# Kernel tuning notes

Measured on AMD Instinct MI355X. Metric: run time of the kernel, lower is better.

Reference implementation:

```python
"""Hybrid diffusion backbone block: 4 interleaved layers over a context prefix plus latent tokens.

Inputs:
  x      (BATCH, SEQ, D_MODEL)      noisy latent tokens (flattened GRID_W-wide latent grid)
  c      (BATCH, D_MODEL)           per-sample conditioning vector (timestep + pooled condition)
  ctx    (BATCH, CTX_LEN, D_MODEL)  context token sequence (un-noised prefix of the trunk)
  c_ctx  (D_MODEL,)                 learned conditioning vector used for context tokens
  plus all learned parameters (stacked per layer).
Output:
  (BATCH, SEQ, D_MODEL) latent stream after the final RMSNorm.

Layer l: macaron half SwiGLU FFN -> token mixer (l mod 2: 0 = grouped 2-D Fourier mixing,
1 = bidirectional chunkwise retention) -> macaron half SwiGLU FFN; each sub-layer is pre-RMSNorm,
adaLN modulated (shift / scale / gate) and added residually. Context tokens share all weights, are
modulated by c_ctx, and only read context; latent tokens read context through the retention states.
"""
import jax, jax.numpy as jnp
from jax import lax
import numpy as np

D_MODEL = 1024
BATCH = 2
SEQ = 16384
DEPTH = 4

CTX_LEN = 256
GRID_W = 64
N_MIXERS = 2
FFN_DIM = 2816
N_FOURIER_GROUPS = 4
FOURIER_GROUP_DIM = D_MODEL // N_FOURIER_GROUPS
RET_HEADS = 4
RET_QK_DIM = D_MODEL // RET_HEADS
RET_V_DIM = 2 * D_MODEL // RET_HEADS
RET_QK_TOTAL = RET_HEADS * RET_QK_DIM
RET_V_TOTAL = RET_HEADS * RET_V_DIM
RET_IN_DIM = 2 * RET_QK_TOTAL + 2 * RET_V_TOTAL
RET_CHUNK = 128
ROPE_BASE = 10000.0
N_MOD = 9
NORM_EPS = 1e-6
N_FOURIER_LAYERS = (DEPTH + N_MIXERS - 1) // N_MIXERS
N_RET_LAYERS = DEPTH // N_MIXERS


def rmsnorm(x, g):
    xf = x.astype(jnp.float32)
    y = xf * lax.rsqrt(jnp.mean(xf * xf, axis=-1, keepdims=True) + NORM_EPS)
    return (y * g.astype(jnp.float32)).astype(x.dtype)


def modulate(h, shift, scale):
    return h * (1 + scale) + shift


def swiglu(h, w_gate, w_up, w_down):
    return (jax.nn.silu(h @ w_gate) * (h @ w_up)) @ w_down


def fourier_mix(h):
    b, n, d = h.shape
    hg = h.reshape(b, n, N_FOURIER_GROUPS, FOURIER_GROUP_DIM).astype(jnp.float32)
    f = jnp.fft.fft2(hg, axes=(1, 3), norm="ortho").real
    return f.reshape(b, n, d).astype(h.dtype)


def fourier_layer(h_lat, h_ctx, w, bias):
    y_lat = fourier_mix(h_lat) @ w + bias
    y_ctx = None if h_ctx is None else fourier_mix(h_ctx) @ w + bias
    return y_lat, y_ctx


def axial_rope(n_tokens):
    rows = n_tokens // GRID_W
    row = jnp.repeat(jnp.arange(rows, dtype=jnp.float32), GRID_W)
    col = jnp.tile(jnp.arange(GRID_W, dtype=jnp.float32), rows)
    n_freq = RET_QK_DIM // 4
    inv_freq = ROPE_BASE ** (-jnp.arange(n_freq, dtype=jnp.float32) / n_freq)
    ang = jnp.concatenate([row[:, None] * inv_freq, col[:, None] * inv_freq], axis=-1)
    return jnp.cos(ang), jnp.sin(ang)


def apply_rope(t, cos, sin):
    t1, t2 = jnp.split(t, 2, axis=-1)
    cos = cos.astype(t.dtype)
    sin = sin.astype(t.dtype)
    return jnp.concatenate([t1 * cos - t2 * sin, t2 * cos + t1 * sin], axis=-1)


def ret_project(h, w_in):
    b, n, _ = h.shape
    p = h @ w_in
    q, k, v, g = jnp.split(p, [RET_QK_TOTAL, 2 * RET_QK_TOTAL, 2 * RET_QK_TOTAL + RET_V_TOTAL], axis=-1)
    q = q.reshape(b, n, RET_HEADS, RET_QK_DIM).transpose(0, 2, 1, 3)
    k = k.reshape(b, n, RET_HEADS, RET_QK_DIM).transpose(0, 2, 1, 3) * (RET_QK_DIM ** -0.5)
    v = v.reshape(b, n, RET_HEADS, RET_V_DIM).transpose(0, 2, 1, 3)
    return q, k, v, g


def retention_scan(q, k, v, lg, s0):
    """Chunkwise-recurrent retention in one direction.
    q, k: (B, H, N, dk); v: (B, H, N, dv); lg: (H,) log-decay (<0); s0: (B, H, dk, dv).
    Returns y (B, H, N, dv) and the final state (B, H, dk, dv)."""
    b, h, n, dk = q.shape
    dv = v.shape[-1]
    nc = n // RET_CHUNK
    dt = q.dtype
    pos = jnp.arange(RET_CHUNK, dtype=jnp.float32)
    diff = pos[:, None] - pos[None, :]
    intra = jnp.where(diff >= 0, jnp.exp(lg[:, None, None] * jnp.maximum(diff, 0.0)), 0.0).astype(dt)
    q_dec = jnp.exp(lg[:, None] * (pos + 1.0))[:, :, None].astype(dt)
    k_dec = jnp.exp(lg[:, None] * (RET_CHUNK - 1.0 - pos))[:, :, None].astype(dt)
    chunk_dec = jnp.exp(lg * RET_CHUNK)[:, None, None].astype(dt)

    def to_chunks(t):
        return jnp.moveaxis(t.reshape(b, h, nc, RET_CHUNK, t.shape[-1]), 2, 0)

    def step(s, qkv):
        qc, kc, vc = qkv
        scores = jnp.einsum('bhid,bhjd->bhij', qc, kc) * intra
        y = (jnp.einsum('bhij,bhje->bhie', scores, vc)
             + jnp.einsum('bhid,bhde->bhie', qc * q_dec, s))
        s = chunk_dec * s + jnp.einsum('bhjd,bhje->bhde', kc * k_dec, vc)
        return s, y

    s_final, y = lax.scan(step, s0, (to_chunks(q), to_chunks(k), to_chunks(v)))
    y = jnp.moveaxis(y, 0, 2).reshape(b, h, n, dv)
    return y, s_final


def bidirectional_retention(q, k, v, lg_fwd, lg_bwd, s_fwd, s_bwd):
    y_f, s_f = retention_scan(q, k, v, lg_fwd, s_fwd)
    y_b_rev, s_b = retention_scan(jnp.flip(q, 2), jnp.flip(k, 2), jnp.flip(v, 2), lg_bwd, s_bwd)
    return y_f + jnp.flip(y_b_rev, 2), s_f, s_b


def ret_output(y, g, w_out):
    b, h, n, dv = y.shape
    yf = y.astype(jnp.float32)
    mu = jnp.mean(yf, axis=-1, keepdims=True)
    var = jnp.mean(jnp.square(yf - mu), axis=-1, keepdims=True)
    yn = ((yf - mu) * lax.rsqrt(var + NORM_EPS)).astype(g.dtype)
    yn = yn.transpose(0, 2, 1, 3).reshape(b, n, h * dv)
    return (jax.nn.silu(g) * yn) @ w_out


def retention_layer(h_lat, h_ctx, w_in, w_out, decay, cos, sin, need_ctx_out):
    lg = -jnp.abs(decay.astype(jnp.float32))
    qc, kc, vc, gc = ret_project(h_ctx, w_in)
    zeros = jnp.zeros((h_ctx.shape[0], RET_HEADS, RET_QK_DIM, RET_V_DIM), vc.dtype)
    yc, s_f, s_b = bidirectional_retention(qc, kc, vc, lg[0], lg[1], zeros, zeros)
    ql, kl, vl, gl = ret_project(h_lat, w_in)
    ql = apply_rope(ql, cos, sin)
    kl = apply_rope(kl, cos, sin)
    yl, _, _ = bidirectional_retention(ql, kl, vl, lg[0], lg[1], s_f, s_b)
    y_lat = ret_output(yl, gl, w_out)
    y_ctx = ret_output(yc, gc, w_out) if need_ctx_out else None
    return y_lat, y_ctx


def setup_inputs(seed: int = 0) -> dict:
    key = jax.random.key(seed)
    ks = jax.random.split(key, 16)
    f32 = jnp.float32
    base_rate = -np.log(1.0 - 2.0 ** (-5.0 - np.arange(RET_HEADS, dtype=np.float32)))
    base_rate = jnp.asarray(base_rate, dtype=f32)
    return {
        "x": jax.random.normal(ks[0], (BATCH, SEQ, D_MODEL), f32),
        "c": jax.random.normal(ks[1], (BATCH, D_MODEL), f32),
        "ctx": jax.random.normal(ks[2], (BATCH, CTX_LEN, D_MODEL), f32),
        "c_ctx": jax.random.normal(ks[3], (D_MODEL,), f32),
        "ada_w": jax.random.normal(ks[4], (DEPTH, D_MODEL, N_MOD * D_MODEL), f32) * (0.5 * D_MODEL ** -0.5),
        "ada_b": jax.random.normal(ks[5], (DEPTH, N_MOD * D_MODEL), f32) * 0.01,
        "norm_g": 1.0 + 0.02 * jax.random.normal(ks[6], (DEPTH, 3, D_MODEL), f32),
        "final_g": 1.0 + 0.02 * jax.random.normal(ks[7], (D_MODEL,), f32),
        "ffn_w_gate": jax.random.normal(ks[8], (DEPTH, 2, D_MODEL, FFN_DIM), f32) * D_MODEL ** -0.5,
        "ffn_w_up": jax.random.normal(ks[9], (DEPTH, 2, D_MODEL, FFN_DIM), f32) * D_MODEL ** -0.5,
        "ffn_w_down": jax.random.normal(ks[10], (DEPTH, 2, FFN_DIM, D_MODEL), f32) * FFN_DIM ** -0.5,
        "four_w": jax.random.normal(ks[11], (N_FOURIER_LAYERS, D_MODEL, D_MODEL), f32) * D_MODEL ** -0.5,
        "four_b": jax.random.normal(ks[12], (N_FOURIER_LAYERS, D_MODEL), f32) * 0.01,
        "ret_w_in": jax.random.normal(ks[13], (N_RET_LAYERS, D_MODEL, RET_IN_DIM), f32) * D_MODEL ** -0.5,
        "ret_w_out": jax.random.normal(ks[14], (N_RET_LAYERS, RET_V_TOTAL, D_MODEL), f32) * RET_V_TOTAL ** -0.5,
        "ret_decay": base_rate * (1.0 + 0.05 * jax.random.normal(ks[15], (N_RET_LAYERS, 2, RET_HEADS), f32)),
    }


def reference(x, c, ctx, c_ctx, ada_w, ada_b, norm_g, final_g, ffn_w_gate, ffn_w_up, ffn_w_down,
              four_w, four_b, ret_w_in, ret_w_out, ret_decay):
    cos, sin = axial_rope(x.shape[1])
    silu_c = jax.nn.silu(c)
    silu_cc = jax.nn.silu(c_ctx)
    for l in range(DEPTH):
        last = l == DEPTH - 1
        mixer = l % N_MIXERS
        slot = l // N_MIXERS
        ctx_read = (not last) or (mixer == 1)
        m_lat = jnp.split((silu_c @ ada_w[l] + ada_b[l])[:, None, :], N_MOD, axis=-1)
        m_ctx = jnp.split(silu_cc @ ada_w[l] + ada_b[l], N_MOD, axis=-1)

        def half_ffn(t, m, j):
            h = modulate(rmsnorm(t, norm_g[l, j]), m[3 * j], m[3 * j + 1])
            return t + 0.5 * m[3 * j + 2] * swiglu(h, ffn_w_gate[l, j // 2], ffn_w_up[l, j // 2],
                                                  ffn_w_down[l, j // 2])

        x = half_ffn(x, m_lat, 0)
        if ctx_read:
            ctx = half_ffn(ctx, m_ctx, 0)

        h_lat = modulate(rmsnorm(x, norm_g[l, 1]), m_lat[3], m_lat[4])
        h_ctx = modulate(rmsnorm(ctx, norm_g[l, 1]), m_ctx[3], m_ctx[4]) if ctx_read else None
        if mixer == 0:
            y_lat, y_ctx = fourier_layer(h_lat, h_ctx, four_w[slot], four_b[slot])
        else:
            y_lat, y_ctx = retention_layer(h_lat, h_ctx, ret_w_in[slot], ret_w_out[slot], ret_decay[slot],
                                           cos, sin, not last)
        x = x + m_lat[5] * y_lat
        if not last:
            ctx = ctx + m_ctx[5] * y_ctx

        x = half_ffn(x, m_lat, 2)
        if not last:
            ctx = half_ffn(ctx, m_ctx, 2)
    return rmsnorm(x, final_g)
```

## Files before the change

### kernel.hip

```cpp
#include <hip/hip_runtime.h>
#include <hip/hip_cooperative_groups.h>
#include <cstdio>
namespace cg = cooperative_groups;

typedef _Float16 h16;
typedef __attribute__((ext_vector_type(8))) _Float16 h16x8;
typedef __attribute__((ext_vector_type(4))) _Float16 h16x4;
typedef __attribute__((ext_vector_type(4))) float f32x4;

#define NLAT 32768
#define NCTX 512
#define MT 33280
#define NMT 260
#define FF 2816
#define LDK 72

struct Params {
  const float *x, *c, *ctx, *c_ctx, *ada_w, *ada_b, *norm_g, *final_g, *wg, *wu, *wd, *four_w, *four_b, *rwi, *rwo, *rdec;
  float* out;
  char* ws;
};

constexpr size_t AL(size_t x) { return (x + 255) & ~size_t(255); }
constexpr size_t OFF_MODS = 0;
constexpr size_t OFF_D1 = OFF_MODS + AL(4 * 3 * 9216 * 4);
constexpr size_t OFF_D2 = OFF_D1 + AL(256 * 128 * 2);
constexpr size_t OFF_D3 = OFF_D2 + AL(256 * 256 * 2);
constexpr size_t OFF_TW = OFF_D3 + AL(512 * 256 * 2);
constexpr size_t OFF_ROPE = OFF_TW + AL(128 * 128 * 2 * 4);
constexpr size_t OFF_CTXX = OFF_ROPE + AL(256 * 64 * 2 * 4);
constexpr size_t OFF_GN = OFF_CTXX + AL(512 * 1024 * 4);
constexpr size_t OFF_WF = OFF_GN + AL(33280 * 4 * 2 * 4);
constexpr size_t OFF_WGU0 = OFF_WF + AL(2 * 1024 * 2048 * 2);
constexpr size_t OFF_WD0 = OFF_WGU0 + AL(5632 * 1024 * 2);
constexpr size_t OFF_WGU1 = OFF_WD0 + AL(1024 * 2816 * 2);
constexpr size_t OFF_WD1 = OFF_WGU1 + AL(5632 * 1024 * 2);
constexpr size_t OFF_WRI = OFF_WD1 + AL(1024 * 2816 * 2);
constexpr size_t OFF_WRO = OFF_WRI + AL(6144 * 1024 * 2);
constexpr size_t OFF_R0 = OFF_WRO + AL(1024 * 2048 * 2);
constexpr size_t SZ_Y = (size_t)33280 * 2048 * 2;
constexpr size_t OFF_ACT = OFF_R0;
constexpr size_t OFF_AP = OFF_R0;
constexpr size_t OFF_FH = OFF_R0 + SZ_Y;
constexpr size_t OFF_Q = OFF_R0;
constexpr size_t OFF_KT = OFF_Q + (size_t)33280 * 1024 * 2;
constexpr size_t OFF_VT = OFF_KT + (size_t)33280 * 1024 * 2;
#ifdef DIAG_YSRC
constexpr size_t OFF_Y1 = OFF_R0;
#else
constexpr size_t OFF_Y1 = OFF_R0 + 2 * SZ_Y;
#endif
constexpr size_t OFF_Y2 = OFF_R0 + 3 * SZ_Y;
constexpr size_t OFF_H = OFF_Y2;
constexpr size_t OFF_BAR = OFF_R0 + 4 * SZ_Y;
constexpr size_t WS_NEED = OFF_BAR + 16384;

#define SMEM_BYTES 73728
#define ROPE_INLINE 1
#define DIAG_SWAP 0

__device__ __forceinline__ float silu_f(float v) { return v / (1.f + __expf(-v)); }

#define LD_FOREACH(X) X(0, r0) X(1, r1) X(2, r2) X(3, r3) X(4, r4) X(5, r5) X(6, r6) X(7, r7)
template <int ROWS, bool SCALE>
struct LdRM {
  static constexpr int N = ROWS / 32;
  static constexpr bool kSwz = false;
  const h16* src; long ld; const float* ks; int k0;
  uint4 r0, r1, r2, r3, r4, r5, r6, r7;
  __device__ __forceinline__ void init(const h16* s, long l, const float* kscale = nullptr) { src = s; ld = l; ks = kscale; k0 = 0; }
  __device__ __forceinline__ void fetch(int kk0, int tid) {
    k0 = kk0;
#define X(i, R) if (i < N) { int v = tid + i * 256; int r = v >> 3, kv = v & 7; R = *(const uint4*)(src + (long)r * ld + kk0 + kv * 8); }
    LD_FOREACH(X)
#undef X
  }
  __device__ __forceinline__ void commit1(h16* s, int tid, int i, uint4 R) {
    int v = tid + i * 256; int r = v >> 3, kv = v & 7;
    if (SCALE) {
      h16x8 hv = __builtin_bit_cast(h16x8, R);
      h16x8 o;
#pragma unroll
      for (int e = 0; e < 8; ++e) o[e] = (h16)((float)hv[e] * ks[k0 + kv * 8 + e]);
      *(h16x8*)(s + r * LDK + kv * 8) = o;
    } else {
      *(uint4*)(s + r * LDK + kv * 8) = R;
    }
  }
  __device__ __forceinline__ void commit(h16* s, int tid) {
#define X(i, R) if (i < N) commit1(s, tid, i, R);
    LD_FOREACH(X)
#undef X
  }
  __device__ __forceinline__ const h16* slice(const h16* sdef, int) const { return sdef; }
  __device__ __forceinline__ int lds() const { return LDK; }
};

typedef __attribute__((ext_vector_type(2))) _Float16 h16x2;
template <int ROWS>
struct LdTR {
  static_assert(ROWS == 128, "LdTR is written for 128-row tiles");
  static constexpr bool kSwz = true;
  const h16* src; long ld;
  uint4 r0, r1, r2, r3;
  __device__ __forceinline__ void init(const h16* s, long l) { src = s; ld = l; }
  __device__ __forceinline__ void fetch(int kk0, int tid) {
    { int kp = tid >> 4, rv = tid & 15; const h16* p = src + (long)(kk0 + 2 * kp) * ld + rv * 8; r0 = *(const uint4*)p; r1 = *(const uint4*)(p + ld); }
    { int kp = (tid >> 4) + 16, rv = tid & 15; const h16* p = src + (long)(kk0 + 2 * kp) * ld + rv * 8; r2 = *(const uint4*)p; r3 = *(const uint4*)(p + ld); }
  }
  __device__ __forceinline__ void commit2(h16* s, int kp, int rv, uint4 A, uint4 B) {
    h16x8 ha = __builtin_bit_cast(h16x8, A), hb = __builtin_bit_cast(h16x8, B);
    const int k = 2 * kp;
    const int kpos = (((k >> 3) ^ (rv & 7)) << 3) | (k & 7);
#pragma unroll
    for (int e = 0; e < 8; ++e) { h16x2 pk = {ha[e], hb[e]}; *(h16x2*)(s + (rv * 8 + e) * LDK + kpos) = pk; }
  }
  __device__ __forceinline__ void commit(h16* s, int tid) {
    commit2(s, tid >> 4, tid & 15, r0, r1);
    commit2(s, (tid >> 4) + 16, tid & 15, r2, r3);
  }
  __device__ __forceinline__ const h16* slice(const h16* sdef, int) const { return sdef; }
  __device__ __forceinline__ int lds() const { return LDK; }
};

struct LdRes {
  static constexpr bool kSwz = false;
  const h16* base; int ld;
  __device__ __forceinline__ void fetch(int, int) {}
  __device__ __forceinline__ void commit(h16*, int) {}
  __device__ __forceinline__ const h16* slice(const h16*, int s) const { return base + s * 64; }
  __device__ __forceinline__ int lds() const { return ld; }
};

template <int WM, int WN, bool SWA = false, bool SWB = false>
__device__ __forceinline__ void mma64(f32x4 (&acc)[WM][WN], const h16* pa, int lda, const h16* pb, int ldb, int fr, int fq) {
  const int fx = fr >> 3;
#pragma unroll
  for (int ks = 0; ks < 2; ++ks) {
    h16x8 a[WM], b[WN];
#pragma unroll
    for (int m = 0; m < WM; ++m) a[m] = *(const h16x8*)(pa + (m * 16 + fr) * lda + (SWA ? (((ks * 4 + fq) ^ ((2 * m + fx) & 7)) * 8) : (ks * 32 + fq * 8)));
#pragma unroll
    for (int n = 0; n < WN; ++n) b[n] = *(const h16x8*)(pb + (n * 16 + fr) * ldb + (SWB ? (((ks * 4 + fq) ^ ((2 * n + fx) & 7)) * 8) : (ks * 32 + fq * 8)));

// ... 245 lines not shown
    }
  }
  return c;
}
__device__ __forceinline__ void conv_load(const ConvJob& c, int tid, float4& v0, float4& v1, float4& v2, float4& v3) {
  const float* s0 = c.src + (long)(c.k0 + (tid >> 4)) * c.src_ld + c.n0 + (tid & 15) * 4;
  v0 = *(const float4*)s0; v1 = *(const float4*)(s0 + 16 * c.src_ld); v2 = *(const float4*)(s0 + 32 * c.src_ld); v3 = *(const float4*)(s0 + 48 * c.src_ld);
}
__device__ __forceinline__ void conv_store(const ConvJob& c, float* tile, int tid, float4 v0, float4 v1, float4 v2, float4 v3) {
  {
    float* t = tile + (tid >> 4) * 65 + (tid & 15) * 4;
    t[0] = v0.x; t[1] = v0.y; t[2] = v0.z; t[3] = v0.w;
    t[16 * 65] = v1.x; t[16 * 65 + 1] = v1.y; t[16 * 65 + 2] = v1.z; t[16 * 65 + 3] = v1.w;
    t[32 * 65] = v2.x; t[32 * 65 + 1] = v2.y; t[32 * 65 + 2] = v2.z; t[32 * 65 + 3] = v2.w;
    t[48 * 65] = v3.x; t[48 * 65 + 1] = v3.y; t[48 * 65 + 2] = v3.z; t[48 * 65 + 3] = v3.w;
  }
  __syncthreads();
  int nn = tid >> 2, kq = (tid & 3) * 16;
  h16x8 o0, o1;
#pragma unroll
  for (int e = 0; e < 8; ++e) { o0[e] = (h16)tile[(kq + e) * 65 + nn]; o1[e] = (h16)tile[(kq + 8 + e) * 65 + nn]; }
  int drow = conv_map(c.mode, c.n0 + nn);
  h16* d = c.dst + (long)drow * c.dst_ld + c.k0 + kq;
  *(h16x8*)d = o0; *(h16x8*)(d + 8) = o1;
  __syncthreads();
}

__device__ __forceinline__ void phase_norm(const Params& p, int l, int j, bool first, int extra, char* smem, int tid) {
  const int wid = tid >> 6, lane = tid & 63;
  h16* H = (h16*)(p.ws + OFF_H);
  const float* g = p.norm_g + (l * 3 + j) * 1024;
  for (int row0 = (blockIdx.x * 4 + wid) * 4; row0 < MT; row0 += gridDim.x * 16) {
    float4 v[4][4]; float ss[4];
#pragma unroll
    for (int r = 0; r < 4; ++r) {
      const float* xr = res_src(p, first, row0 + r);
#pragma unroll
      for (int i = 0; i < 4; ++i) v[r][i] = ((const float4*)xr)[lane + 64 * i];
    }
#pragma unroll
    for (int r = 0; r < 4; ++r) {
      float a = 0.f;
#pragma unroll
      for (int i = 0; i < 4; ++i) a += v[r][i].x * v[r][i].x + v[r][i].y * v[r][i].y + v[r][i].z * v[r][i].z + v[r][i].w * v[r][i].w;
      ss[r] = rsqrtf(wave_sum(a, lane) * (1.f / 1024.f) + 1e-6f);
    }
    int s = modset(row0);
    const float* sh = mod_ptr(p, l, s, 3 * j);
    const float* sc = mod_ptr(p, l, s, 3 * j + 1);
#pragma unroll
    for (int i = 0; i < 4; ++i) {
      int c4 = lane + 64 * i;
      float4 gg = ((const float4*)g)[c4], s4 = ((const float4*)sh)[c4], c4v = ((const float4*)sc)[c4];
#pragma unroll
      for (int r = 0; r < 4; ++r) {
        h16x4 o;
        o[0] = (h16)(((v[r][i].x * ss[r]) * gg.x) * (1.f + c4v.x) + s4.x);
        o[1] = (h16)(((v[r][i].y * ss[r]) * gg.y) * (1.f + c4v.y) + s4.y);
        o[2] = (h16)(((v[r][i].z * ss[r]) * gg.z) * (1.f + c4v.z) + s4.z);
        o[3] = (h16)(((v[r][i].w * ss[r]) * gg.w) * (1.f + c4v.w) + s4.w);
        *(h16x4*)(H + (long)(row0 + r) * 1024 + c4 * 4) = o;
      }
    }
  }
  if (extra == 1) {
    float* tile = (float*)smem;
    const bool ret = (l & 1) == 1;
    const int njobs = 6 * 704 + (ret ? 2048 : 0);
    int job = blockIdx.x;
    float4 c0, c1, c2, c3;
    ConvJob cj;
    if (job < njobs) { cj = conv_decode(p, l, job); conv_load(cj, tid, c0, c1, c2, c3); }
    while (job < njobs) {
      const int nj = job + gridDim.x;
      float4 d0 = c0, d1 = c1, d2 = c2, d3 = c3;
      ConvJob cc = cj;
      if (nj < njobs) { cj = conv_decode(p, l, nj); conv_load(cj, tid, c0, c1, c2, c3); }
      conv_store(cc, tile, tid, d0, d1, d2, d3);
      job = nj;
    }
  } else if (extra == 2) {
    const h16* Y1 = (const h16*)(p.ws + OFF_Y1);
    float* gn = (float*)(p.ws + OFF_GN);
    for (int row0 = (blockIdx.x * 4 + wid) * 2; row0 < MT; row0 += gridDim.x * 8) {
      h16x8 hv[2][4];
#pragma unroll
      for (int r = 0; r < 2; ++r)
#pragma unroll
        for (int hh = 0; hh < 4; ++hh) hv[r][hh] = *(const h16x8*)(Y1 + (long)(row0 + r) * 2048 + hh * 512 + lane * 8);
#pragma unroll
      for (int r = 0; r < 2; ++r)
#pragma unroll
        for (int hh = 0; hh < 4; ++hh) {
          float f[8], s = 0.f;
#pragma unroll
          for (int e = 0; e < 8; ++e) { f[e] = (float)hv[r][hh][e]; s += f[e]; }
          s = wave_sum(s, lane);
          float mu = s * (1.f / 512.f), q = 0.f;
#pragma unroll
          for (int e = 0; e < 8; ++e) { float d = f[e] - mu; q += d * d; }
          q = wave_sum(q, lane);
          if (lane == 0) { int w = (row0 + r) * 4 + hh; gn[w * 2] = mu; gn[w * 2 + 1] = rsqrtf(q * (1.f / 512.f) + 1e-6f); }
        }
    }
  }
}

__device__ __forceinline__ void phase_g1(const Params& p, int f, char* smem, int tid) {
  h16* sA = (h16*)smem; h16* sB = sA + 128 * LDK;
  const int wid = tid >> 6, lane = tid & 63, fr = lane & 15, fq = lane >> 4, wr = wid >> 1, wc = wid & 1;
  const h16* H = (const h16*)(p.ws + OFF_H);
  const h16* W = (const h16*)(p.ws + (f == 0 ? OFF_WGU0 : OFF_WGU1));
  h16* act = (h16*)(p.ws + OFF_ACT);
  XcdWalk xw; xw.init();
  const int ng = xw.xcd & 3, mh = xw.xcd >> 2;
  Ld2 la, lb;
  int u = xw.li;
  if (u < 130 * 11) {
    la.init(W + (long)(ng * 11 + u % 11) * 128 * 1024, 1024, tid); lb.init(H + (long)(mh * 130 + u / 11) * 128 * 1024, 1024, tid);
    g2_prefetch(la, lb);
  }
  for (; u < 130 * 11; u += xw.nloc) {
    int mt = mh * 130 + u / 11, nt = ng * 11 + u % 11;
    f32x4 acc[4][4]; acc_zero<4, 4>(acc);
    gemm_stream2t<true>(acc, la, lb, 16, sA, tid);
    {
      int un = u + xw.nloc;
      if (un < 130 * 11) {
        la.init(W + (long)(ng * 11 + un % 11) * 128 * 1024, 1024, tid); lb.init(H + (long)(mh * 130 + un / 11) * 128 * 1024, 1024, tid);
        g2_prefetch(la, lb);
      }
    }
#pragma unroll
    for (int n = 0; n < 4; ++n) {
      long token = mt * 128 + wc * 64 + n * 16 + fr;
      h16* dst = act + token * FF + nt * 64 + fq * 4;
#pragma unroll
      for (int q = 0; q < 2; ++q) {
        h16x4 o;
#pragma unroll
        for (int j = 0; j < 4; ++j) o[j] = (h16)(silu_f(acc[2 * q][n][j]) * acc[2 * q + 1][n][j]);
        *(h16x4*)(dst + (wr * 2 + q) * 16) = o;
      }
    }
  }
}

__device__ __forceinline__ void phase_gemm_res(const Params& p, const h16* A, int K, const h16* B, int l, int gate_idx, float coef, const float* bias,
                               bool first, char* smem, int tid) {
  h16* sA = (h16*)smem;
  const int wid = tid >> 6, lane = tid & 63, fr = lane & 15, fq = lane >> 4, wr = wid >> 1, wc = wid & 1;
  XcdWalk xw; xw.init();
  const int ng = xw.xcd & 1, mq = xw.xcd >> 1;
  Ld2 la, lb;
  int u = xw.li;
  if (u < 256) {
    la.init(B + (long)(4 * ng + (u & 3)) * 128 * K, K, tid); lb.init(A + (long)(mq * 65 + (u >> 2)) * 128 * K, K, tid);
    g2_prefetch(la, lb);
  }
  for (; u < 256; u += xw.nloc) {
    int mt = mq * 65 + (u >> 2), nt = 4 * ng + (u & 3);
    f32x4 acc[4][4]; acc_zero<4, 4>(acc);
    gemm_stream2t<true>(acc, la, lb, K / 64, sA, tid);
    {
      int un = u + xw.nloc;
      if (un < 256) {
        la.init(B + (long)(4 * ng + (un & 3)) * 128 * K, K, tid); lb.init(A + (long)(mq * 65 + (un >> 2)) * 128 * K, K, tid);
        g2_prefetch(la, lb);
      }
    }
    int s = modset(mt * 128);
    const float* gate = mod_ptr(p, l, s, gate_idx);
#pragma unroll
    for (int n = 0; n < 4; ++n) {
      int row = mt * 128 + wc * 64 + n * 16 + fr;
      const float* xs = res_src(p, first, row);
      float* xd = res_dst(p, row);
#pragma unroll
      for (int m = 0; m < 4; ++m) {
        int col = nt * 128 + wr * 64 + m * 16 + fq * 4;
        float4 xv = *(const float4*)(xs + col), g4 = *(const float4*)(gate + col);
        float4 b4 = bias ? *(const float4*)(bias + col) : float4{0.f, 0.f, 0.f, 0.f};
        float4 o;
        o.x = xv.x + coef * g4.x * (acc[m][n][0] + b4.x);
        o.y = xv.y + coef * g4.y * (acc[m][n][1] + b4.y);
        o.z = xv.z + coef * g4.z * (acc[m][n][2] + b4.z);
        o.w = xv.w + coef * g4.w * (acc[m][n][3] + b4.w);
        *(float4*)(xd + col) = o;
      }
    }
  }
  {
    h16* qA = (h16*)smem; h16* qB = (h16*)(smem + 18432);
    const int tid2 = ((wr * 2 + wc) << 6) | (fq << 4) | fr;
    const int w4 = wr * 2 + wc;
    for (int v = xw.li; v < 16; v += xw.nloc) {
      int uu = 256 + (v >> 2), qr = v & 3;
      int mt = mq * 65 + (uu >> 2), nt = 4 * ng + (uu & 3);
      f32x4 acc[2][2]; acc_zero<2, 2>(acc);
      LdRM<128, false> lw; lw.init(B + (long)nt * 128 * K, K);
      LdRM<32, false> lx; lx.init(A + ((long)mt * 128 + qr * 32) * K, K);
      gemm_stream<2, 2, 4, 1>(acc, lw, lx, K / 64, qA, qB, tid2);
      int s = modset(mt * 128);
      const float* gate = mod_ptr(p, l, s, gate_idx);
#pragma unroll
      for (int n = 0; n < 2; ++n) {
        int row = mt * 128 + qr * 32 + n * 16 + fr;
        const float* xs = res_src(p, first, row);
        float* xd = res_dst(p, row);
#pragma unroll
        for (int m = 0; m < 2; ++m) {
          int col = nt * 128 + w4 * 32 + m * 16 + fq * 4;
          float4 xv = *(const float4*)(xs + col), g4 = *(const float4*)(gate + col);
          float4 b4 = bias ? *(const float4*)(bias + col) : float4{0.f, 0.f, 0.f, 0.f};
          float4 o;
          o.x = xv.x + coef * g4.x * (acc[m][n][0] + b4.x);
          o.y = xv.y + coef * g4.y * (acc[m][n][1] + b4.y);
          o.z = xv.z + coef * g4.z * (acc[m][n][2] + b4.z);
          o.w = xv.w + coef * g4.w * (acc[m][n][3] + b4.w);
          *(float4*)(xd + col) = o;
        }
      }
    }
  }
}

__device__ __forceinline__ void phase_s1(const Params& p, char* smem, int tid) {
  h16* sA = (h16*)smem; h16* sB = sA + 128 * LDK;
  const int wid = tid >> 6, lane = tid & 63, fr = lane & 15, fq = lane >> 4, wr = wid >> 1, wc = wid & 1;
  const h16* H = (const h16*)(p.ws + OFF_H);
  h16* AP = (h16*)(p.ws + OFF_AP); h16* FH = (h16*)(p.ws + OFF_FH);
  const float* TW = (const float*)(p.ws + OFF_TW);
  for (int job = blockIdx.x; job < 4096 + 64; job += gridDim.x) {
    f32x4 acc[4][4]; acc_zero<4, 4>(acc);
    if (job < 4096) {
      int mtile = job & 1, ct = (job >> 1) & 7, n2 = (job >> 4) & 127, b = job >> 11;
      LdRM<128, false> la; la.init((const h16*)(p.ws + OFF_D1) + mtile * 128 * 128, 128);
      LdTR<128> lb; lb.init(H + ((long)(b * 16384 + n2) * 1024 + ct * 128), 128 * 1024);
      gemm_stream<4, 4, 2, 2>(acc, la, lb, 2, sA, sB, tid);
#pragma unroll
      for (int m = 0; m < 4; ++m)
#pragma unroll
        for (int jp = 0; jp < 2; ++jp) {
          int row = mtile * 128 + wr * 64 + m * 16 + fq * 4 + 2 * jp; int k1 = row >> 1;
          float c = TW[(k1 * 128 + n2) * 2], s = TW[(k1 * 128 + n2) * 2 + 1];
          h16* d = AP + ((long)(b * 128 + k1) * 256 + 2 * n2) * 1024 + ct * 128 + wc * 64 + fr;
#pragma unroll
          for (int n = 0; n < 4; ++n) {
            float ar = acc[m][n][2 * jp], ai = acc[m][n][2 * jp + 1];
            d[n * 16] = (h16)(ar * c + ai * s);
            d[1024 + n * 16] = (h16)(ai * c - ar * s);
          }
        }
    } else {
      int jc = job - 4096; int mtile = jc & 3, ct = (jc >> 2) & 7, b = jc >> 5;
      LdRM<128, false> la; la.init((const h16*)(p.ws + OFF_D3) + mtile * 128 * 256, 256);
      LdTR<128> lb; lb.init(H + ((long)(NLAT + b * 256) * 1024 + ct * 128), 1024);
      gemm_stream<4, 4, 2, 2>(acc, la, lb, 4, sA, sB, tid);
#pragma unroll
      for (int m = 0; m < 4; ++m)
#pragma unroll
        for (int j = 0; j < 4; ++j) {
          int row = mtile * 128 + wr * 64 + m * 16 + fq * 4 + j; int k = row >> 1, c = row & 1;
          h16* d = FH + (long)(NLAT + b * 256 + k) * 2048 + c * 1024 + ct * 128 + wc * 64 + fr;
#pragma unroll
          for (int n = 0; n < 4; ++n) d[n * 16] = (h16)acc[m][n][j];
        }
    }
  }
}
// ... 278 lines not shown
#pragma unroll
          for (int jj = 0; jj < 4; ++jj) {
            int d = dbase + n * 16 - m * 16 - jj;
            float w = d == 0 ? 2.f : __expf((d > 0 ? lgf : lgb) * fabsf((float)d));
            hv[jj] = (h16)(acc[m][n][jj] * w);
          }
          *(h16x4*)(sP + i * 136 + j0) = hv;
        }
    }
    __syncthreads();
#pragma unroll 1
    for (int dvt = 0; dvt < 4; ++dvt) {
      f32x4 y[4][4]; acc_zero<4, 4>(y);
      LdRM<128, false> vb; vb.init(Vt + ((long)(cgk * 4 + hh) * 512 + dvt * 128) * 128, 128);
      LdRes pb; pb.base = sP; pb.ld = 136;
      gemm_stream<4, 4, 2, 2>(y, vb, pb, 2, sB2, sA, tid);
#pragma unroll
      for (int n = 0; n < 4; ++n) {
        long row = cgk * 128 + wc * 64 + n * 16 + fr;
        long base = row * 2048 + hh * 512 + dvt * 128 + wr * 64 + fq * 4;
#pragma unroll
        for (int m = 0; m < 4; ++m) {
          long idx = base + m * 16;
          h16x4 y1 = *(const h16x4*)(Y1 + idx), y2 = *(const h16x4*)(Y2 + idx), o;
#pragma unroll
          for (int j = 0; j < 4; ++j) o[j] = (h16)(y[m][n][j] + (float)y1[j] + (float)y2[j]);
          *(h16x4*)(Y1 + idx) = o;
        }
        asm volatile("" ::: "memory");
      }
    }
  }
}

__device__ __forceinline__ void phase_r5(const Params& p, char* smem, int tid) {
  h16* sA = (h16*)smem; h16* sB = sA + 128 * LDK;
  const int wid = tid >> 6, lane = tid & 63, fr = lane & 15, fq = lane >> 4, wr = wid >> 1, wc = wid & 1;
  const h16* H = (const h16*)(p.ws + OFF_H);
  const h16* W = (const h16*)(p.ws + OFF_WRI) + (long)4096 * 1024;
  h16* Y1 = (h16*)(p.ws + OFF_Y1);
  const float* gn = (const float*)(p.ws + OFF_GN);
  XcdWalk xw; xw.init();
  Ld2 la, lb;
  int u = xw.li;
  if (u < NMT * 2) {
    la.init(W + (long)(xw.xcd * 2 + (u & 1)) * 128 * 1024, 1024, tid); lb.init(H + (long)(u >> 1) * 128 * 1024, 1024, tid);
    g2_prefetch(la, lb);
  }
  for (; u < NMT * 2; u += xw.nloc) {
    int mt = u >> 1, nt = xw.xcd * 2 + (u & 1);
    f32x4 acc[4][4]; acc_zero<4, 4>(acc);
    gemm_stream2t<true>(acc, la, lb, 16, sA, tid);
    {
      int un = u + xw.nloc;
      if (un < NMT * 2) {
        la.init(W + (long)(xw.xcd * 2 + (un & 1)) * 128 * 1024, 1024, tid); lb.init(H + (long)(un >> 1) * 128 * 1024, 1024, tid);
        g2_prefetch(la, lb);
      }
    }
    int hh = nt >> 2;
#pragma unroll
    for (int n = 0; n < 4; ++n) {
      long row = mt * 128 + wc * 64 + n * 16 + fr;
      float mu = gn[(row * 4 + hh) * 2], rs = gn[(row * 4 + hh) * 2 + 1];
      h16* yp = Y1 + row * 2048 + nt * 128 + wr * 64 + fq * 4;
#pragma unroll
      for (int m = 0; m < 4; ++m) {
        h16x4 yv = *(const h16x4*)(yp + m * 16);
        h16x4 o;
#pragma unroll
        for (int j = 0; j < 4; ++j) {
          float yn = (float)(h16)(((float)yv[j] - mu) * rs);
          o[j] = (h16)(silu_f(acc[m][n][j]) * yn);
        }
        *(h16x4*)(yp + m * 16) = o;
      }
      asm volatile("" ::: "memory");
    }
  }
}

__device__ __forceinline__ void phase_final(const Params& p, int tid) {
  const int wid = tid >> 6, lane = tid & 63;
  for (int row0 = (blockIdx.x * 4 + wid) * 4; row0 < NLAT; row0 += gridDim.x * 16) {
    float4 v[4][4]; float rr[4];
#pragma unroll
    for (int r = 0; r < 4; ++r) {
      const float* xr = p.out + (long)(row0 + r) * 1024;
#pragma unroll
      for (int i = 0; i < 4; ++i) v[r][i] = ((const float4*)xr)[lane + 64 * i];
    }
#pragma unroll
    for (int r = 0; r < 4; ++r) {
      float a = 0.f;
#pragma unroll
      for (int i = 0; i < 4; ++i) a += v[r][i].x * v[r][i].x + v[r][i].y * v[r][i].y + v[r][i].z * v[r][i].z + v[r][i].w * v[r][i].w;
      rr[r] = rsqrtf(wave_sum(a, lane) * (1.f / 1024.f) + 1e-6f);
    }
#pragma unroll
    for (int i = 0; i < 4; ++i) {
      int c4 = lane + 64 * i;
      float4 gg = ((const float4*)p.final_g)[c4];
#pragma unroll
      for (int r = 0; r < 4; ++r) {
        float4 o; o.x = (v[r][i].x * rr[r]) * gg.x; o.y = (v[r][i].y * rr[r]) * gg.y; o.z = (v[r][i].z * rr[r]) * gg.z; o.w = (v[r][i].w * rr[r]) * gg.w;
        ((float4*)(p.out + (long)(row0 + r) * 1024))[c4] = o;
      }
    }
  }
}

#define XB_TMO      128
#define XB_XCNT(j)  (256  + 64 * (j))
#define XB_XSUB(j)  (1280 + 64 * (j))
#define XB_XGEN(j)  (2304 + 64 * (j))
#define XB_TOP      3328
#define XB_TOPGEN   3392
#define XCD_BAR_WORDS 3456
#define XB_SPIN_CAP (1u << 20)
#define LAS __attribute__((address_space(3)))
__device__ __forceinline__ unsigned xb_ld(unsigned* p) { return __hip_atomic_load(p, __ATOMIC_RELAXED, __HIP_MEMORY_SCOPE_AGENT); }
__device__ __forceinline__ unsigned xb_add(unsigned* p, unsigned v) { return __hip_atomic_fetch_add(p, v, __ATOMIC_RELAXED, __HIP_MEMORY_SCOPE_AGENT); }
__device__ __forceinline__ unsigned xb_xcc_id() { return (unsigned)__builtin_amdgcn_s_getreg((3 << 11) | 20) & 0xFu; }
#define XB_SPIN(cond, bar) do { unsigned _sp = 0; while (cond) { __builtin_amdgcn_s_sleep(1); \
    if ((++_sp & 255u) == 0u) { if (xb_ld(&(bar)[XB_TMO])) break; if (_sp > XB_SPIN_CAP) { atomicAdd(&(bar)[XB_TMO], 1u); break; } } } } while (0)
struct XcdBarrier { unsigned* bar; unsigned x; volatile LAS unsigned* st; };
__device__ __forceinline__ XcdBarrier xcd_barrier_post(unsigned* bar, volatile LAS unsigned* st, bool leader) {
  XcdBarrier b; b.bar = bar; b.x = xb_xcc_id(); b.st = st;
  if (leader) (void)xb_add(&bar[XB_XCNT(b.x)], 1u);
  return b;
}
__device__ __forceinline__ void xcd_barrier_complete(unsigned* bar, unsigned x, unsigned& nloc, unsigned& nx) {
  const unsigned G = gridDim.x * gridDim.y * gridDim.z;
  unsigned sum, cnt, mine, sp = 0u;
  for (;;) {
    sum = 0u; cnt = 0u; mine = 0u;
#pragma unroll
    for (unsigned j = 0; j < 16; ++j) { const unsigned c = xb_ld(&bar[XB_XCNT(j)]); sum += c; cnt += (c > 0u) ? 1u : 0u; mine = (j == x) ? c : mine; }
    if (sum == G) break;
    __builtin_amdgcn_s_sleep(1);
    if ((++sp & 255u) == 0u) { if (xb_ld(&bar[XB_TMO])) break; if (sp > XB_SPIN_CAP) { atomicAdd(&bar[XB_TMO], 1u); break; } }
  }
  nloc = mine > 0u ? mine : 1u; nx = cnt > 0u ? cnt : 1u;
}
__device__ __forceinline__ void xcd_barrier(const XcdBarrier& b, bool leader) {
  asm volatile("s_waitcnt vmcnt(0)" ::: "memory");
  __syncthreads();
  if (leader) {
    unsigned* bar = b.bar;
    __builtin_amdgcn_s_waitcnt(0);
    unsigned nloc = b.st[0], nx = b.st[1];
    if (nloc == 0u) { xcd_barrier_complete(bar, b.x, nloc, nx); b.st[0] = nloc; b.st[1] = nx; }
    const unsigned old = xb_add(&bar[XB_XSUB(b.x)], 1u);
    const unsigned gen = old / nloc;
    if (old + 1u == (gen + 1u) * nloc) {
      __builtin_amdgcn_fence(__ATOMIC_RELEASE, "agent");
      asm volatile("s_waitcnt vmcnt(0)" ::: "memory");
      const unsigned og = xb_add(&bar[XB_TOP], 1u);
      const unsigned tg = og / nx;
      if (og + 1u == (tg + 1u) * nx) xb_add(&bar[XB_TOPGEN], 1u);
      else XB_SPIN(xb_ld(&bar[XB_TOPGEN]) == tg, bar);
      __builtin_amdgcn_fence(__ATOMIC_ACQUIRE, "agent");
      xb_add(&bar[XB_XGEN(b.x)], 1u);
      asm volatile("s_waitcnt vmcnt(0)" ::: "memory");
    } else {
      XB_SPIN(xb_ld(&bar[XB_XGEN(b.x)]) == gen, bar);
      __builtin_amdgcn_fence(__ATOMIC_ACQUIRE, "agent");
      asm volatile("s_waitcnt vmcnt(0)" ::: "memory");
    }
  }
  __syncthreads();
}

enum { PH_NORM0, PH_G1A, PH_G2A, PH_NORM1, PH_S1, PH_S2, PH_FG, PH_R1, PH_R2, PH_R3, PH_R4, PH_R5, PH_R6, PH_NORM2, PH_G1B, PH_G2B };
#define NSTEPS 48

__device__ __forceinline__ void run_step(const Params& p, int step, char* smem, int tid) {
  if (step == 0) { phase_prep(p, smem, tid); return; }
  if (step == NSTEPS - 1) { phase_final(p, tid); return; }
  int s = step - 1, l, idx;
  if (s < 10) { l = 0; idx = s; } else if (s < 23) { l = 1; idx = s - 10; } else if (s < 33) { l = 2; idx = s - 23; } else { l = 3; idx = s - 33; }
  bool ret = (l & 1) == 1; int slot = l >> 1;
  int ph;
  if (idx < 4) ph = idx;
  else if (!ret) ph = (idx < 7) ? (PH_S1 + idx - 4) : (PH_NORM2 + idx - 7);
  else ph = (idx < 10) ? (PH_R1 + idx - 4) : (PH_NORM2 + idx - 10);
#ifdef SKIP_MASK
  if ((SKIP_MASK >> ph) & 1) return;
#endif
  const h16* act = (const h16*)(p.ws + OFF_ACT);
// ... 85 lines not shown
```

Measured before the change: 12.26 ms.

## Simplify norm-stat and final-norm loops, hoist gate loads, use fast reciprocal in SiLU

SiLU now multiplies by a hardware reciprocal approximation (rcp) instead of doing a full-precision divide. The group-norm statistics loop and the final RMSNorm loop drop their multi-row per-wave batching and handle one row or group per wave, which lowers register pressure but gives up some memory-level parallelism. In the residual epilogue, the gate and bias vectors are loaded once per column and pre-scaled by coef, instead of being reloaded for every row. These are small local changes in memory-bound and epilogue phases, and the approximate reciprocal slightly changes numerics.

```diff
diff --git a/kernel.hip b/kernel.hip
--- a/kernel.hip
+++ b/kernel.hip
@@ -59,7 +59,7 @@
 #define ROPE_INLINE 1
 #define DIAG_SWAP 0
 
-__device__ __forceinline__ float silu_f(float v) { return v / (1.f + __expf(-v)); }
+__device__ __forceinline__ float silu_f(float v) { return v * __builtin_amdgcn_rcpf(1.f + __expf(-v)); }
 
 #define LD_FOREACH(X) X(0, r0) X(1, r1) X(2, r2) X(3, r3) X(4, r4) X(5, r5) X(6, r6) X(7, r7)
 template <int ROWS, bool SCALE>
@@ -471,26 +471,18 @@
   } else if (extra == 2) {
     const h16* Y1 = (const h16*)(p.ws + OFF_Y1);
     float* gn = (float*)(p.ws + OFF_GN);
-    for (int row0 = (blockIdx.x * 4 + wid) * 2; row0 < MT; row0 += gridDim.x * 8) {
-      h16x8 hv[2][4];
-#pragma unroll
-      for (int r = 0; r < 2; ++r)
-#pragma unroll
-        for (int hh = 0; hh < 4; ++hh) hv[r][hh] = *(const h16x8*)(Y1 + (long)(row0 + r) * 2048 + hh * 512 + lane * 8);
-#pragma unroll
-      for (int r = 0; r < 2; ++r)
-#pragma unroll
-        for (int hh = 0; hh < 4; ++hh) {
-          float f[8], s = 0.f;
-#pragma unroll
-          for (int e = 0; e < 8; ++e) { f[e] = (float)hv[r][hh][e]; s += f[e]; }
-          s = wave_sum(s, lane);
-          float mu = s * (1.f / 512.f), q = 0.f;
-#pragma unroll
-          for (int e = 0; e < 8; ++e) { float d = f[e] - mu; q += d * d; }
-          q = wave_sum(q, lane);
-          if (lane == 0) { int w = (row0 + r) * 4 + hh; gn[w * 2] = mu; gn[w * 2 + 1] = rsqrtf(q * (1.f / 512.f) + 1e-6f); }
-        }
+    for (int w = blockIdx.x * 4 + wid; w < MT * 4; w += gridDim.x * 4) {
+      int row = w >> 2, hh = w & 3;
+      h16x8 hv = *(const h16x8*)(Y1 + (long)row * 2048 + hh * 512 + lane * 8);
+      float f[8], s = 0.f;
+#pragma unroll
+      for (int e = 0; e < 8; ++e) { f[e] = (float)hv[e]; s += f[e]; }
+      s = wave_sum(s, lane);
+      float mu = s * (1.f / 512.f), q = 0.f;
+#pragma unroll
+      for (int e = 0; e < 8; ++e) { float d = f[e] - mu; q += d * d; }
+      q = wave_sum(q, lane);
+      if (lane == 0) { gn[w * 2] = mu; gn[w * 2 + 1] = rsqrtf(q * (1.f / 512.f) + 1e-6f); }
     }
   }
 }
@@ -560,6 +552,14 @@
     }
     int s = modset(mt * 128);
     const float* gate = mod_ptr(p, l, s, gate_idx);
+    float4 gq[4], bq[4];
+#pragma unroll
+    for (int m = 0; m < 4; ++m) {
+      int col = nt * 128 + wr * 64 + m * 16 + fq * 4;
+      float4 g4 = *(const float4*)(gate + col);
+      gq[m] = float4{coef * g4.x, coef * g4.y, coef * g4.z, coef * g4.w};
+      bq[m] = bias ? *(const float4*)(bias + col) : float4{0.f, 0.f, 0.f, 0.f};
+    }
 #pragma unroll
     for (int n = 0; n < 4; ++n) {
       int row = mt * 128 + wc * 64 + n * 16 + fr;
@@ -568,13 +568,12 @@
 #pragma unroll
       for (int m = 0; m < 4; ++m) {
         int col = nt * 128 + wr * 64 + m * 16 + fq * 4;
-        float4 xv = *(const float4*)(xs + col), g4 = *(const float4*)(gate + col);
-        float4 b4 = bias ? *(const float4*)(bias + col) : float4{0.f, 0.f, 0.f, 0.f};
+        float4 xv = *(const float4*)(xs + col);
         float4 o;
-        o.x = xv.x + coef * g4.x * (acc[m][n][0] + b4.x);
-        o.y = xv.y + coef * g4.y * (acc[m][n][1] + b4.y);
-        o.z = xv.z + coef * g4.z * (acc[m][n][2] + b4.z);
-        o.w = xv.w + coef * g4.w * (acc[m][n][3] + b4.w);
+        o.x = xv.x + gq[m].x * (acc[m][n][0] + bq[m].x);
+        o.y = xv.y + gq[m].y * (acc[m][n][1] + bq[m].y);
+        o.z = xv.z + gq[m].z * (acc[m][n][2] + bq[m].z);
+        o.w = xv.w + gq[m].w * (acc[m][n][3] + bq[m].w);
         *(float4*)(xd + col) = o;
       }
     }
@@ -1019,30 +1018,19 @@
 
 __device__ __forceinline__ void phase_final(const Params& p, int tid) {
   const int wid = tid >> 6, lane = tid & 63;
-  for (int row0 = (blockIdx.x * 4 + wid) * 4; row0 < NLAT; row0 += gridDim.x * 16) {
-    float4 v[4][4]; float rr[4];
-#pragma unroll
-    for (int r = 0; r < 4; ++r) {
-      const float* xr = p.out + (long)(row0 + r) * 1024;
-#pragma unroll
-      for (int i = 0; i < 4; ++i) v[r][i] = ((const float4*)xr)[lane + 64 * i];
-    }
-#pragma unroll
-    for (int r = 0; r < 4; ++r) {
-      float a = 0.f;
-#pragma unroll
-      for (int i = 0; i < 4; ++i) a += v[r][i].x * v[r][i].x + v[r][i].y * v[r][i].y + v[r][i].z * v[r][i].z + v[r][i].w * v[r][i].w;
-      rr[r] = rsqrtf(wave_sum(a, lane) * (1.f / 1024.f) + 1e-6f);
-    }
+  for (int row = blockIdx.x * 4 + wid; row < NLAT; row += gridDim.x * 4) {
+    float* xr = p.out + (long)row * 1024;
+    float4 v[4]; float ss = 0.f;
+#pragma unroll
+    for (int i = 0; i < 4; ++i) { v[i] = ((const float4*)xr)[lane + 64 * i]; ss += v[i].x * v[i].x + v[i].y * v[i].y + v[i].z * v[i].z + v[i].w * v[i].w; }
+    ss = wave_sum(ss, lane);
+    float r = rsqrtf(ss * (1.f / 1024.f) + 1e-6f);
 #pragma unroll
     for (int i = 0; i < 4; ++i) {
       int c4 = lane + 64 * i;
       float4 gg = ((const float4*)p.final_g)[c4];
-#pragma unroll
-      for (int r = 0; r < 4; ++r) {
-        float4 o; o.x = (v[r][i].x * rr[r]) * gg.x; o.y = (v[r][i].y * rr[r]) * gg.y; o.z = (v[r][i].z * rr[r]) * gg.z; o.w = (v[r][i].w * rr[r]) * gg.w;
-        ((float4*)(p.out + (long)(row0 + r) * 1024))[c4] = o;
-      }
+      float4 o; o.x = (v[i].x * r) * gg.x; o.y = (v[i].y * r) * gg.y; o.z = (v[i].z * r) * gg.z; o.w = (v[i].w * r) * gg.w;
+      ((float4*)xr)[c4] = o;
     }
   }
 }
```

Result: no change. 12.13 ms (-1.1%).
